# Kernel optimization log

Hardware: AMD Instinct MI355X
Metric: run time of the kernel (lower is better)

The kernel has to match this reference:

```python
"""Hybrid decoder layer with parallel head groups (Hymba-style integration).

One trunk layer, sandwich-normalised:
  h   = RMSNorm_pre(x)
  qkv = h @ W_in   (single combined projection; columns partitioned among head groups)
  group A (8 heads): stick-breaking attention (no softmax, no positions, strictly causal)
  group B (8 heads): rotary + causal dilated sliding-window attention, three
                     (window, dilation) branches (128,1),(512,4),(2048,16) per head,
                     combined by their softmax denominators (LongNet)
  each group's heads are RMS-normalised with a learned gain, concatenated, W_out
  x   = x + RMSNorm_post(mix)
  x   = x + RMSNorm_post(ConvGeGLU(RMSNorm_pre(x)))   (causal depthwise conv, width 3)

Inputs: x (BATCH, SEQ, D_MODEL) float32 and per-layer parameters stacked on a
leading DEPTH axis. Output: (BATCH, SEQ, D_MODEL).
"""
import jax, jax.numpy as jnp
from jax import lax

D_MODEL = 2048
BATCH = 8
SEQ = 2048
DEPTH = 1

HEAD_DIM = 128
N_HEADS = D_MODEL // HEAD_DIM
N_HEADS_SB = N_HEADS // 2
N_HEADS_DIL = N_HEADS - N_HEADS_SB
D_SB = N_HEADS_SB * HEAD_DIM
D_DIL = N_HEADS_DIL * HEAD_DIM
QKV_WIDTH = 3 * (D_SB + D_DIL)
DILATED_BRANCHES = ((128, 1), (512, 4), (2048, 16))
QUERY_BLOCK = 128
D_FF = 5504
CONV_WIDTH = 3
ROPE_THETA = 10000.0
RMS_EPS = 1e-6


def rmsnorm(x, gain):
    xf = x.astype(jnp.float32)
    y = xf * lax.rsqrt(jnp.mean(xf * xf, axis=-1, keepdims=True) + RMS_EPS)
    return (y * gain.astype(jnp.float32)).astype(x.dtype)


def head_rmsnorm(o, gain):
    H, Dh = o.shape[1], o.shape[3]
    of = o.astype(jnp.float32)
    y = of * lax.rsqrt(jnp.mean(of * of, axis=-1, keepdims=True) + RMS_EPS)
    return (y * gain.astype(jnp.float32).reshape(1, H, 1, Dh)).astype(o.dtype)


def apply_rope(x):
    S, Dh = x.shape[2], x.shape[3]
    inv_freq = ROPE_THETA ** (-jnp.arange(0, Dh, 2, dtype=jnp.float32) / Dh)
    ang = jnp.arange(S, dtype=jnp.float32)[:, None] * inv_freq[None, :]
    cos, sin = jnp.cos(ang), jnp.sin(ang)
    x1, x2 = jnp.split(x.astype(jnp.float32), 2, axis=-1)
    out = jnp.concatenate([x1 * cos - x2 * sin, x2 * cos + x1 * sin], axis=-1)
    return out.astype(x.dtype)


def to_heads(t, n_heads):
    B, S, _ = t.shape
    return t.reshape(B, S, n_heads, HEAD_DIM).transpose(0, 2, 1, 3)


def stick_breaking_attention(q, k, v):
    S, Dh = q.shape[2], q.shape[3]
    scale = Dh ** -0.5
    outs = []
    for blk in range(S // QUERY_BLOCK):
        q0 = blk * QUERY_BLOCK
        n_keys = q0 + QUERY_BLOCK
        q_blk = q[:, :, q0:n_keys]
        k_pre, v_pre = k[:, :, :n_keys], v[:, :, :n_keys]
        z = jnp.einsum('bhqd,bhkd->bhqk', q_blk, k_pre).astype(jnp.float32) * scale
        q_pos = q0 + jnp.arange(QUERY_BLOCK)
        k_pos = jnp.arange(n_keys)
        causal = k_pos[None, :] < q_pos[:, None]
        log_beta = jax.nn.log_sigmoid(z)
        log_keep = jnp.where(causal, jax.nn.log_sigmoid(-z), 0.0)
        log_remain = lax.cumsum(log_keep, axis=3, reverse=True) - log_keep
        a = jnp.where(causal, jnp.exp(log_beta + log_remain), 0.0)
        outs.append(jnp.einsum('bhqk,bhkd->bhqd', a.astype(v.dtype), v_pre))
    return jnp.concatenate(outs, axis=2)


def dilated_branch(q, k, v, window, dilation):
    B, H, S, Dh = q.shape
    n_back = window // dilation
    QB = QUERY_BLOCK
    L = S // dilation
    n_blocks = -(-L // QB)
    Lp = n_blocks * QB
    scale = Dh ** -0.5

    def to_sub(t):
        return t.reshape(B, H, L, dilation, Dh).transpose(0, 1, 3, 2, 4)

    qs = jnp.pad(to_sub(q), ((0, 0), (0, 0), (0, 0), (0, Lp - L), (0, 0)))
    pad_kv = ((0, 0), (0, 0), (0, 0), (QB, Lp - L), (0, 0))
    ks = jnp.pad(to_sub(k), pad_kv)
    vs = jnp.pad(to_sub(v), pad_kv)
    qb = qs.reshape(B, H, dilation, n_blocks, QB, Dh)

    def band(t):
        prev = t[:, :, :, :Lp].reshape(B, H, dilation, n_blocks, QB, Dh)
        cur = t[:, :, :, QB:QB + Lp].reshape(B, H, dilation, n_blocks, QB, Dh)
        return jnp.concatenate([prev, cur], axis=4)

    kb, vb = band(ks), band(vs)
    s = jnp.einsum('bhrnqd,bhrnkd->bhrnqk', qb, kb).astype(jnp.float32) * scale
    q_idx = jnp.arange(n_blocks)[:, None] * QB + jnp.arange(QB)[None, :]
    k_idx = jnp.arange(n_blocks)[:, None] * QB - QB + jnp.arange(2 * QB)[None, :]
    dist = q_idx[:, :, None] - k_idx[:, None, :]
    valid = (dist >= 0) & (dist <= n_back) & (k_idx[:, None, :] >= 0)
    s = jnp.where(valid, s, -jnp.inf)
    m = jnp.max(s, axis=-1, keepdims=True)
    p = jnp.exp(s - m)
    den = jnp.sum(p, axis=-1, keepdims=True)
    out = jnp.einsum('bhrnqk,bhrnkd->bhrnqd', p.astype(v.dtype), vb).astype(jnp.float32) / den
    lse = (m + jnp.log(den))[..., 0]
    out = out.reshape(B, H, dilation, Lp, Dh)[:, :, :, :L]
    out = out.transpose(0, 1, 3, 2, 4).reshape(B, H, S, Dh)
    lse = lse.reshape(B, H, dilation, Lp)[:, :, :, :L].transpose(0, 1, 3, 2).reshape(B, H, S)
    return out, lse


def dilated_attention(q, k, v):
    outs, lses = [], []
    for window, dilation in DILATED_BRANCHES:
        o, l = dilated_branch(q, k, v, window, dilation)
        outs.append(o)
        lses.append(l)
    w = jax.nn.softmax(jnp.stack(lses, axis=0), axis=0)
    out = jnp.sum(w[..., None] * jnp.stack(outs, axis=0), axis=0)
    return out.astype(q.dtype)


def conv_geglu_ffn(h, w_up, conv_w, conv_b, w_down):
    S = h.shape[1]
    u = jnp.einsum('bsd,df->bsf', h, w_up)
    up = jnp.pad(u, ((0, 0), (CONV_WIDTH - 1, 0), (0, 0)))
    u = sum(up[:, j:j + S] * conv_w[j] for j in range(CONV_WIDTH)) + conv_b
    gate, val = jnp.split(u, 2, axis=-1)
    y = jax.nn.gelu(gate, approximate=True) * val
    return jnp.einsum('bsf,fd->bsd', y, w_down)


def setup_inputs(seed: int = 0) -> dict:
    key = jax.random.key(seed)
    ks = jax.random.split(key, 16)
    f32 = jnp.float32

    def gain(k, n):
        return 1.0 + 0.05 * jax.random.normal(k, (DEPTH, n), f32)

    return {
        'x': jax.random.normal(ks[0], (BATCH, SEQ, D_MODEL), f32),
        'pre_mix_gain': gain(ks[1], D_MODEL),
        'post_mix_gain': gain(ks[2], D_MODEL),
        'pre_ffn_gain': gain(ks[3], D_MODEL),
        'post_ffn_gain': gain(ks[4], D_MODEL),
        'w_in': jax.random.normal(ks[5], (DEPTH, D_MODEL, QKV_WIDTH), f32) * D_MODEL ** -0.5,
        'sb_out_gain': gain(ks[6], D_SB),
        'dil_out_gain': gain(ks[7], D_DIL),
        'w_out': jax.random.normal(ks[8], (DEPTH, D_SB + D_DIL, D_MODEL), f32) * (D_SB + D_DIL) ** -0.5,
        'w_up': jax.random.normal(ks[9], (DEPTH, D_MODEL, 2 * D_FF), f32) * D_MODEL ** -0.5,
        'conv_w': jax.random.normal(ks[10], (DEPTH, CONV_WIDTH, 2 * D_FF), f32) * CONV_WIDTH ** -0.5,
        'conv_b': 0.02 * jax.random.normal(ks[11], (DEPTH, 2 * D_FF), f32),
        'w_down': jax.random.normal(ks[12], (DEPTH, D_FF, D_MODEL), f32) * D_FF ** -0.5,
    }


def reference(x, pre_mix_gain, post_mix_gain, pre_ffn_gain, post_ffn_gain, w_in,
              sb_out_gain, dil_out_gain, w_out, w_up, conv_w, conv_b, w_down):
    splits = [D_SB, 2 * D_SB, 3 * D_SB, 3 * D_SB + D_DIL, 3 * D_SB + 2 * D_DIL]
    for layer in range(DEPTH):
        h = rmsnorm(x, pre_mix_gain[layer])
        proj = jnp.einsum('bsd,de->bse', h, w_in[layer])
        q_sb, k_sb, v_sb, q_dl, k_dl, v_dl = jnp.split(proj, splits, axis=-1)
        o_sb = stick_breaking_attention(to_heads(q_sb, N_HEADS_SB), to_heads(k_sb, N_HEADS_SB),
                                        to_heads(v_sb, N_HEADS_SB))
        o_dl = dilated_attention(apply_rope(to_heads(q_dl, N_HEADS_DIL)),
                                 apply_rope(to_heads(k_dl, N_HEADS_DIL)),
                                 to_heads(v_dl, N_HEADS_DIL))
        o_sb = head_rmsnorm(o_sb, sb_out_gain[layer])
        o_dl = head_rmsnorm(o_dl, dil_out_gain[layer])
        B, _, S, _ = o_sb.shape
        mixed = jnp.concatenate([o_sb.transpose(0, 2, 1, 3).reshape(B, S, D_SB),
                                 o_dl.transpose(0, 2, 1, 3).reshape(B, S, D_DIL)], axis=-1)
        mix_out = jnp.einsum('bse,ed->bsd', mixed, w_out[layer])
        x = x + rmsnorm(mix_out, post_mix_gain[layer])
        h = rmsnorm(x, pre_ffn_gain[layer])
        f = conv_geglu_ffn(h, w_up[layer], conv_w[layer], conv_b[layer], w_down[layer])
        x = x + rmsnorm(f, post_ffn_gain[layer])
    return x
```

## Files before the change

### kernel.hip

```cpp
#include <hip/hip_runtime.h>
#include <hip/hip_cooperative_groups.h>
#include <cstdio>
#include <cstdint>
namespace cg = cooperative_groups;
#ifndef ONE_LAUNCH
#define ONE_LAUNCH 1
#endif
namespace pg8 {
#define PG8_LAS __attribute__((address_space(3)))
typedef unsigned short bf16_t;
typedef short bf16x8 __attribute__((ext_vector_type(8)));
typedef float f32x4 __attribute__((ext_vector_type(4)));
typedef unsigned u32x4 __attribute__((ext_vector_type(4)));
constexpr int BM = 256, BK = 64, HALF = 128, HTB = HALF * BK * 2  , STAGE_BYTES = 8 * HTB, NXCD = 8, WGM = 2;

__host__ __device__ __forceinline__ int lds_byte(int r, int c) { const int st = (r >> 4) * 2 + (c >> 5), rr = r & 15, cc = c & 31, ob = rr * 64 + cc * 2; return st * 1024 + (ob ^ (((ob >> 9) & 1) << 5)); }
__host__ __device__ __forceinline__ void stage_rc(int b, int& R, int& C) { const int st = b / 1024, sb = b % 1024, swz = sb ^ (((sb >> 9) & 1) << 5); R = (st >> 1) * 16 + swz / 64; C = (st & 1) * 32 + (swz % 64) / 2; }
__host__ __device__ __forceinline__ int perm32(int rho) { const int n = rho >> 4, i = rho & 15; return 8 * (i >> 2) + 4 * n + (i & 3); }

struct Unit { int pm, pn; };
struct Gemm { const bf16_t* A; const bf16_t* Bt; int M, N, K; };

struct StaticOrder {
    int nM, nN, nwg, G, c;
// ... 188 lines not shown
            PG8_LDB(B0, 0, 0); PG8_LDB(B1, 0, 1); PG8_SCHED; PG8_LDA(At, 0, 0); PG8_STAGE(PG8_SA(1, 1), a1 + hstep, voffA);
            PG8_WAIT_V(8); PG8_WAIT_L(0); PG8_BAR; PG8_MMA(0, 0, At, B0); PG8_MMA(0, 1, At, B1); PG8_BAR; PG8_SCHED;
            PG8_LDA(At, 0, 1); PG8_STAGE(PG8_SB(0, 0), b2, voffB); PG8_STAGE(PG8_SB(0, 1), b2 + hstep, voffB); PG8_STAGE(PG8_SA(0, 0), a2, voffA);
            PG8_WAIT_V(8); PG8_WAIT_L(0); PG8_BAR; PG8_MMA(1, 0, At, B0); PG8_MMA(1, 1, At, B1); PG8_BAR; PG8_SCHED;
            PG8_LDB(B0, 1, 0); PG8_LDB(B1, 1, 1); PG8_SCHED; PG8_LDA(At, 1, 0); PG8_STAGE(PG8_SA(0, 1), a2 + hstep, voffA);
            PG8_WAIT_V(8); PG8_WAIT_L(0); PG8_BAR; PG8_MMA(0, 0, At, B0); PG8_MMA(0, 1, At, B1); PG8_BAR; PG8_SCHED;
            PG8_LDA(At, 1, 1); PG8_STAGE(PG8_SB(1, 0), b3, voffB); PG8_STAGE(PG8_SB(1, 1), b3 + hstep, voffB); PG8_STAGE(PG8_SA(1, 0), a3, voffA);
            PG8_WAIT_V(8); PG8_WAIT_L(0); PG8_BAR; PG8_MMA(1, 0, At, B0); PG8_MMA(1, 1, At, B1); PG8_BAR; PG8_SCHED;
            } else {
            PG8_LDB(B0, 0, 0); PG8_SCHED; PG8_LDA(At, 0, 0); PG8_STAGE(PG8_SA(1, 1), a1 + hstep, voffA);
            PG8_WAIT_L(8); PG8_BAR; PG8_WAIT_L(0); PG8_MMA(0, 0, At, B0); PG8_BAR; PG8_SCHED;
            PG8_LDB(B1, 0, 1); PG8_STAGE(PG8_SB(0, 0), b2, voffB);
            PG8_BAR; PG8_WAIT_L(0); PG8_MMA(0, 1, At, B1); PG8_BAR;
            PG8_LDA(At, 0, 1); PG8_STAGE(PG8_SA(0, 0), a2, voffA);
            PG8_BAR; PG8_WAIT_L(0); PG8_MMA(1, 0, At, B0); PG8_BAR; PG8_SCHED;
            PG8_STAGE(PG8_SB(0, 1), b2 + hstep, voffB);
            PG8_WAIT_V(6); PG8_BAR; PG8_MMA(1, 1, At, B1); PG8_BAR;
            PG8_LDB(B0, 1, 0); PG8_SCHED; PG8_LDA(At, 1, 0); PG8_STAGE(PG8_SA(0, 1), a2 + hstep, voffA);
            PG8_WAIT_L(8); PG8_BAR; PG8_WAIT_L(0); PG8_MMA(0, 0, At, B0); PG8_BAR; PG8_SCHED;
            PG8_LDB(B1, 1, 1); PG8_STAGE(PG8_SB(1, 0), b3, voffB);
            PG8_BAR; PG8_WAIT_L(0); PG8_MMA(0, 1, At, B1); PG8_BAR;
            PG8_LDA(At, 1, 1); PG8_STAGE(PG8_SA(1, 0), a3, voffA);
            PG8_BAR; PG8_WAIT_L(0); PG8_MMA(1, 0, At, B0); PG8_BAR; PG8_SCHED;
            PG8_STAGE(PG8_SB(1, 1), b3 + hstep, voffB);
            PG8_WAIT_V(6); PG8_BAR; PG8_MMA(1, 1, At, B1); PG8_BAR;
            }
        }
        if constexpr (ALIGN_EPI) { if (wr == 0) PG8_BAR; }
        if constexpr (!Epi::AFTER_DRAIN) { E(acc, cur, wr, wc, fr, fq); S.done(cur); }
        if (!has_next) break;
#pragma unroll
        for (int a = 0; a < 2; ++a)
#pragma unroll
            for (int b = 0; b < 2; ++b)
#pragma unroll
                for (int m = 0; m < 4; ++m)
#pragma unroll
                    for (int n = 0; n < 2; ++n) acc[a][b][m][n] = (f32x4){0.f, 0.f, 0.f, 0.f};
        cur = nxt; cA = nA; cB = nB; ++ui;
        if constexpr (ALIGN_EPI) { if (wr == 1) PG8_BAR; }
    }
    PG8_WAIT_V(0);
    if constexpr (!ALIGN_EPI) { if (wr == 0) PG8_BAR; }
    PG8_BAR;
    if constexpr (Epi::AFTER_DRAIN) { E.fused(acc, cur, wr, wc, fr, fq, lds, wid, lane); S.done(cur); }
#undef PG8_SA
#undef PG8_SB
#undef PG8_STAGE
#undef PG8_LDA
#undef PG8_LDB
#undef PG8_MMA
#undef PG8_WAIT_V
#undef PG8_WAIT_L
#undef PG8_BAR
#undef PG8_SCHED
}
}
using pg8::bf16_t; using pg8::bf16x8; using pg8::f32x4; using pg8::u32x4;
#define LAS __attribute__((address_space(3)))
typedef float f32x16 __attribute__((ext_vector_type(16)));
using pg8::u32x2;
typedef short s16x4 __attribute__((ext_vector_type(4)));

constexpr int SEQ = 2048, BATCH = 8, M = BATCH * SEQ, D = 2048, NQKV = 6144, DFF = 5504, NUP = 2 * DFF, HD = 128;
constexpr float RMS_EPS = 1e-6f;
constexpr float C2 = 0.08838834764831845f * 1.4426950408889634f;
constexpr int NWAVES = 8, NTHREADS = 512;
constexpr int MHALF = M / 2;
constexpr size_t MiB = 1u << 20;
constexpr size_t WS_ROPE = 1 * MiB;
constexpr size_t WS_WIN = 2 * MiB, WS_WOUT = 26 * MiB, WS_WUP = 34 * MiB, WS_WDOWN = 77 * MiB;
constexpr size_t WS_XN = 100 * MiB;
constexpr size_t WS_OB2 = 100 * MiB, WS_LSE = 132 * MiB;
constexpr size_t WS_QKV = 164 * MiB;
constexpr size_t WS_MIXED = 356 * MiB;
constexpr size_t WS_MIXOUT = 420 * MiB;
constexpr size_t WS_OB0 = 420 * MiB, WS_OB1 = 452 * MiB;
constexpr size_t WS_Y = 164 * MiB;
constexpr size_t WS_HALO = 340 * MiB;
constexpr size_t WS_BAR = 65536;
constexpr size_t WS_RSTD1 = 348 * MiB;
constexpr size_t WS_FLAGS = 0;
constexpr size_t WS_END = 484 * MiB;
constexpr int RING_BYTES = 131072, XCH_OFF = RING_BYTES, LDS_BYTES = RING_BYTES + 8192 + 4096;

__device__ __forceinline__ u32x4 ldntu4(const u32x4* p) { return __builtin_nontemporal_load(p); }
__device__ __forceinline__ u32x2 ldntu2(const u32x2* p) { return __builtin_nontemporal_load(p); }
__device__ __forceinline__ f32x4 ldnt4(const f32x4* p) { return __builtin_nontemporal_load(p); }
__device__ __forceinline__ void stnt4(f32x4* p, f32x4 v) { __builtin_nontemporal_store(v, p); }
__device__ __forceinline__ float wave_sum(float v) {
#pragma unroll
    for (int o = 1; o < 64; o <<= 1) v += __shfl_xor(v, o);
    return v;
}
__device__ __forceinline__ unsigned f2bf(float f) { unsigned u = __builtin_bit_cast(unsigned, f); return (u + 0x7fffu + ((u >> 16) & 1u)) >> 16; }
__device__ __forceinline__ unsigned pk2(float lo, float hi) { unsigned r; asm("v_cvt_pk_bf16_f32 %0, %1, %2" : "=v"(r) : "v"(lo), "v"(hi)); return r; }
__device__ __forceinline__ float bf_lo(unsigned w) { return __builtin_bit_cast(float, w << 16); }
__device__ __forceinline__ float bf_hi(unsigned w) { return __builtin_bit_cast(float, w & 0xffff0000u); }

__device__ __forceinline__ int win_rowmap(int n) { const int seg = n >> 10; if (seg == 3 || seg == 4) { const int w = n & 1023, hh = w >> 7, d = w & 127; return (seg << 10) + (hh << 7) + 2 * (d & 63) + (d >> 6); } return n; }
__device__ __forceinline__ int up_rowmap(int n) { const int f = n < DFF ? n : n - DFF; return (f >> 7) * 256 + (n < DFF ? 0 : 128) + (f & 127); }
template <int MAP> __device__ __forceinline__ void p0_transpose_item(const float* __restrict__ W, int K, int N, bf16_t* WT, LAS float* scr, int item, int lane) {
    const int nblk = N / 32, kb = item / nblk, nb = item % nblk, k0 = 64 * kb, n0 = 32 * nb;
#pragma unroll 8
    for (int i = 0; i < 32; ++i) { const int kk = 2 * i + (lane >> 5); scr[kk * 33 + (lane & 31)] = __builtin_nontemporal_load(W + (size_t)(k0 + kk) * N + n0 + (lane & 31)); }
    asm volatile("s_waitcnt lgkmcnt(0)" ::: "memory");
    const int c = lane & 7;
#pragma unroll
    for (int j = 0; j < 4; ++j) { const int n = (lane >> 3) + 8 * j; const LAS float* s = scr + (8 * c) * 33 + n;
        u32x4 o; o.x = pk2(s[0 * 33], s[1 * 33]); o.y = pk2(s[2 * 33], s[3 * 33]); o.z = pk2(s[4 * 33], s[5 * 33]); o.w = pk2(s[6 * 33], s[7 * 33]);
        const int drow = MAP == 1 ? win_rowmap(n0 + n) : (MAP == 2 ? up_rowmap(n0 + n) : (n0 + n));
        *(u32x4*)(WT + (size_t)drow * K + k0 + 8 * c) = o; }
    asm volatile("s_waitcnt lgkmcnt(0)" ::: "memory");
}
__device__ __forceinline__ void rms_row_to_bf16(const float* xrow, const float* gain, bf16_t* orow, int lane) {
    const f32x4* xr = (const f32x4*)xrow + lane; f32x4 v[8]; float s = 0.f;
#pragma unroll
    for (int j = 0; j < 8; ++j) { v[j] = ldnt4(xr + 64 * j); s += (v[j][0] * v[j][0] + v[j][1] * v[j][1]) + (v[j][2] * v[j][2] + v[j][3] * v[j][3]); }
    const float rstd = 1.f / sqrtf(wave_sum(s) * (1.f / D) + RMS_EPS);
    const f32x4* gr = (const f32x4*)gain + lane; u32x2* o8 = (u32x2*)orow + lane;
#pragma unroll
    for (int j = 0; j < 8; ++j) { const f32x4 g = gr[64 * j]; u32x2 w; w.x = pk2(v[j][0] * rstd * g[0], v[j][1] * rstd * g[1]); w.y = pk2(v[j][2] * rstd * g[2], v[j][3] * rstd * g[3]); o8[64 * j] = w; }
}

namespace att {
constexpr int KST = 272, VST = 320, KTB = 64 * KST, VTB = 64 * VST, BUFB = KTB + VTB;
constexpr int PITCH = NQKV;
constexpr float SB_DONE_BITS = 48.f;
__device__ __forceinline__ constexpr int crow(int r, int hi) { return (r & 3) + 8 * (r >> 2) + 4 * hi; }
struct HalfPair { float lo, up; };
__device__ __forceinline__ HalfPair xhalf(float v) { const auto rr = __builtin_amdgcn_permlane32_swap(__float_as_uint(v), __float_as_uint(v), false, false); return HalfPair{__uint_as_float(rr[0]), __uint_as_float(rr[1])}; }
__device__ __forceinline__ float xhalf_sum(float v) { const HalfPair h = xhalf(v); return h.lo + h.up; }
__device__ __forceinline__ float xhalf_max(float v) { const HalfPair h = xhalf(v); return __builtin_fmaxf(h.lo, h.up); }
__device__ __forceinline__ s16x4 vtr(const LAS unsigned char* p) { return __builtin_bit_cast(s16x4, __builtin_amdgcn_ds_read_tr16_b64_v4i16((LAS s16x4*)p)); }

template <int KIND> __device__ __forceinline__ void subblock(const LAS unsigned char* kt, const LAS unsigned char* vt, const bf16x8 (&qf)[8], f32x16 (&o)[4], float& st0, float& st1, const int mask, const int r32, const int hi, const int lane) {
    f32x16 z = {0.f, 0.f, 0.f, 0.f, 0.f, 0.f, 0.f, 0.f, 0.f, 0.f, 0.f, 0.f, 0.f, 0.f, 0.f, 0.f}, z1 = z;
    const LAS unsigned char* kp = kt + r32 * KST + hi * 16;
#pragma unroll
    for (int d0 = 0; d0 < 8; d0 += 2) { const bf16x8 kf = *(const LAS bf16x8*)(kp + d0 * 32), kg = *(const LAS bf16x8*)(kp + d0 * 32 + 32);
        z = __builtin_amdgcn_mfma_f32_32x32x16_bf16(kf, qf[d0], z, 0, 0, 0); z1 = __builtin_amdgcn_mfma_f32_32x32x16_bf16(kg, qf[d0 + 1], z1, 0, 0, 0); }
    z = z + z1;
    float p[16];
    if (KIND == 0) {
        float L[16];
#pragma unroll
        for (int r = 0; r < 16; ++r) { const float zz = __builtin_fminf(z[r], 120.f); const float e = __builtin_amdgcn_exp2f(zz); float l2 = __builtin_amdgcn_logf(1.f + e);
            if (mask == 1 && !(crow(r, hi) < r32)) l2 = 0.f; L[r] = l2; }
        HalfPair gp[4];
#pragma unroll
        for (int i = 0; i < 4; ++i) gp[i] = xhalf((L[4 * i] + L[4 * i + 1]) + (L[4 * i + 2] + L[4 * i + 3]));
        float t[4]; t[3] = 0.f; t[2] = gp[3].lo + gp[3].up; t[1] = t[2] + (gp[2].lo + gp[2].up); t[0] = t[1] + (gp[1].lo + gp[1].up);
        const float T = t[0] + (gp[0].lo + gp[0].up);
#pragma unroll
        for (int i = 0; i < 4; ++i) { const float b = st0 + t[i] + (hi == 0 ? gp[i].up : 0.f);
            const float w3 = b + L[4 * i + 3], w2 = w3 + L[4 * i + 2], w1 = w2 + L[4 * i + 1], w0 = w1 + L[4 * i + 0];
            p[4 * i + 0] = z[4 * i + 0] - w0; p[4 * i + 1] = z[4 * i + 1] - w1; p[4 * i + 2] = z[4 * i + 2] - w2; p[4 * i + 3] = z[4 * i + 3] - w3; }
#pragma unroll
        for (int r = 0; r < 16; ++r) { float a = __builtin_amdgcn_exp2f(p[r]); if (mask == 1 && !(crow(r, hi) < r32)) a = 0.f; p[r] = a; }
        st0 += T;
    } else {
        float rm = -INFINITY;
#pragma unroll
        for (int r = 0; r < 16; ++r) { float zz = z[r]; if (mask == 1 && crow(r, hi) > r32) zz = -INFINITY; if (mask == 2 && crow(r, hi) < r32) zz = -INFINITY; p[r] = zz; rm = __builtin_fmaxf(rm, zz); }
        rm = xhalf_max(rm);
        if (__any(rm > st0 + 8.f)) { const float mn = __builtin_fmaxf(st0, rm); const float alpha = __builtin_amdgcn_exp2f(st0 - mn); st0 = mn; st1 *= alpha;
#pragma unroll
            for (int d0 = 0; d0 < 4; ++d0) o[d0] = o[d0] * alpha; }
        float s = 0.f;
#pragma unroll
        for (int r = 0; r < 16; ++r) { p[r] = __builtin_amdgcn_exp2f(p[r] - st0); s += p[r]; }
        st1 += s;
    }
    u32x4 pw0, pw1;
    pw0.x = pg8::cvt_pk_bf16(p[0], p[1]); pw0.y = pg8::cvt_pk_bf16(p[2], p[3]); pw0.z = pg8::cvt_pk_bf16(p[4], p[5]); pw0.w = pg8::cvt_pk_bf16(p[6], p[7]);
    pw1.x = pg8::cvt_pk_bf16(p[8], p[9]); pw1.y = pg8::cvt_pk_bf16(p[10], p[11]); pw1.z = pg8::cvt_pk_bf16(p[12], p[13]); pw1.w = pg8::cvt_pk_bf16(p[14], p[15]);
    const bf16x8 pa0 = __builtin_bit_cast(bf16x8, pw0), pa1 = __builtin_bit_cast(bf16x8, pw1);
    const LAS unsigned char* vp = vt + (4 * hi + ((lane & 15) >> 2)) * VST + ((lane >> 4) & 1) * 32 + (lane & 3) * 8;
#pragma unroll
    for (int d0 = 0; d0 < 4; ++d0) {
        const s16x4 a0 = vtr(vp + d0 * 64), a1 = vtr(vp + d0 * 64 + 8 * VST), b0 = vtr(vp + d0 * 64 + 16 * VST), b1 = vtr(vp + d0 * 64 + 24 * VST);
        const bf16x8 va = (bf16x8){a0[0], a0[1], a0[2], a0[3], a1[0], a1[1], a1[2], a1[3]}, vb = (bf16x8){b0[0], b0[1], b0[2], b0[3], b1[0], b1[1], b1[2], b1[3]};
        o[d0] = __builtin_amdgcn_mfma_f32_32x32x16_bf16(va, pa0, o[d0], 0, 0, 0);
        o[d0] = __builtin_amdgcn_mfma_f32_32x32x16_bf16(vb, pa1, o[d0], 0, 0, 0);
    }
}

template <int KIND> __device__ __forceinline__ void attn_unit(LAS unsigned char* lds, const bf16_t* __restrict__ QKV, int rb, int dil, int res0, int isplit, int nt, int ks_first, int kstep,
                                                             int res_w, int lw0, int qcol, int kcol, int vcol, bf16_t* Out, int out_pitch, int ocol, const float* gain, float* lse_out) {
    const int tid = threadIdx.x, lane = tid & 63, r32 = lane & 31, hi = lane >> 5;
    const int tq = rb + (lw0 + r32) * dil + res_w;
    bf16x8 qf[8];
    { const bf16_t* qp = QKV + (size_t)tq * PITCH + qcol + hi * 8;
#pragma unroll
      for (int d0 = 0; d0 < 8; ++d0) qf[d0] = *(const bf16x8*)(qp + d0 * 16); }
    f32x16 o[4];
#pragma unroll
    for (int d0 = 0; d0 < 4; ++d0) o[d0] = (f32x16){0.f, 0.f, 0.f, 0.f, 0.f, 0.f, 0.f, 0.f, 0.f, 0.f, 0.f, 0.f, 0.f, 0.f, 0.f, 0.f};
    float st0 = (KIND == 0) ? 0.f : -INFINITY, st1 = 0.f;
    const int srow = tid >> 4, sch = tid & 15;
    u32x4 krA[2], vrA[2], krB[2], vrB[2];
#define ATT_TILE_GEOM(i, res_i, ks_i) const int sp_ = ((i) >= isplit) ? 1 : 0; const int res_i = res0 + sp_; const int ks_i = ks_first + kstep * ((i) - (sp_ ? isplit : 0));
#define ATT_LOAD(i, KR, VR) do { ATT_TILE_GEOM(i, res_i, ks_i) _Pragma("unroll") for (int c = 0; c < 2; ++c) { const int tok = rb + (ks_i + srow + 32 * c) * dil + res_i; const bf16_t* p = QKV + (size_t)tok * PITCH + sch * 8; \
        KR[c] = *(const u32x4*)(p + kcol); VR[c] = *(const u32x4*)(p + vcol); } } while (0)
#define ATT_STORE(buf, KR, VR) do { _Pragma("unroll") for (int c = 0; c < 2; ++c) { *(LAS u32x4*)(lds + (buf) * BUFB + (srow + 32 * c) * KST + sch * 16) = KR[c]; *(LAS u32x4*)(lds + (buf) * BUFB + KTB + (srow + 32 * c) * VST + sch * 16) = VR[c]; } } while (0)
#define ATT_ITER(i, KRA, VRA, KRB, VRB) do { \
        { const int ip_ = ((i) + 2 < nt) ? (i) + 2 : nt - 1; ATT_LOAD(ip_, KRB, VRB); }     \
        { ATT_TILE_GEOM(i, res_i, ks_i) \
          const bool wdone_ = (KIND == 0) && __all(st0 > SB_DONE_BITS);     \
          if (res_i == res_w && !wdone_) { \
            const LAS unsigned char* kb = lds + ((i) & 1) * BUFB; const LAS unsigned char* vb = kb + KTB; \
            _Pragma("unroll") for (int ss = 0; ss < 2; ++ss) { const int sub = (KIND == 0) ? 1 - ss : ss; const int kss = ks_i + 32 * sub; \
                const bool need = (kss <= lw0) && (KIND == 0 || kss >= lw0 - 128); \
                if (need) { const int mask = (kss == lw0) ? 1 : ((KIND == 1 && kss == lw0 - 128) ? 2 : 0); \
                    subblock<KIND>(kb + sub * 32 * KST, vb + sub * 32 * VST, qf, o, st0, st1, mask, r32, hi, lane); } } \
          } } \
        if (KIND == 0) { const int dn_ = __all(st0 > SB_DONE_BITS) ? 1 : 0; if (lane == 0) dflag[((i) & 1) * 8 + wid] = dn_; } \
        ATT_STORE(((i) + 1) & 1, KRA, VRA);     \
        __syncthreads(); \
        if (KIND == 0) { const u32x4 fa_ = *(const LAS u32x4*)(dflag + ((i) & 1) * 8), fb_ = *(const LAS u32x4*)(dflag + ((i) & 1) * 8 + 4); \
            stop_ = (fa_.x & fa_.y & fa_.z & fa_.w & fb_.x & fb_.y & fb_.z & fb_.w) != 0u; } } while (0)
    ATT_LOAD(0, krA, vrA); ATT_STORE(0, krA, vrA); ATT_LOAD(1, krA, vrA); __syncthreads();
    LAS unsigned* dflag = (LAS unsigned*)(lds + 2 * BUFB); const int wid = tid >> 6; bool stop_ = false;
    for (int i = 0; i < nt; i += 2) { ATT_ITER(i, krA, vrA, krB, vrB); if (stop_) break; ATT_ITER(i + 1, krB, vrB, krA, vrA); if (stop_) break; }
    if (KIND == 0) __syncthreads();
#undef ATT_ITER
#undef ATT_LOAD
#undef ATT_STORE
#undef ATT_TILE_GEOM
    bf16_t* orow = Out + (size_t)tq * out_pitch + ocol + 4 * hi;
    if (KIND == 0) {
        float ss = 0.f;
#pragma unroll
        for (int d0 = 0; d0 < 4; ++d0)
#pragma unroll
            for (int r = 0; r < 16; ++r) ss += o[d0][r] * o[d0][r];
        ss = xhalf_sum(ss);
        const float rstd = 1.f / sqrtf(ss * (1.f / HD) + RMS_EPS);
#pragma unroll
        for (int d0 = 0; d0 < 4; ++d0)
#pragma unroll
            for (int i4 = 0; i4 < 4; ++i4) { const f32x4 g = *(const f32x4*)(gain + ocol + 32 * d0 + 8 * i4 + 4 * hi);
                u32x2 w; w.x = pk2(o[d0][4 * i4] * rstd * g[0], o[d0][4 * i4 + 1] * rstd * g[1]); w.y = pk2(o[d0][4 * i4 + 2] * rstd * g[2], o[d0][4 * i4 + 3] * rstd * g[3]);
                *(u32x2*)(orow + 32 * d0 + 8 * i4) = w; }
    } else {
        const float l = xhalf_sum(st1); const float inv = 1.f / l;
#pragma unroll
        for (int d0 = 0; d0 < 4; ++d0)
#pragma unroll
            for (int i4 = 0; i4 < 4; ++i4) { u32x2 w; w.x = pk2(o[d0][4 * i4] * inv, o[d0][4 * i4 + 1] * inv); w.y = pk2(o[d0][4 * i4 + 2] * inv, o[d0][4 * i4 + 3] * inv);
                *(u32x2*)(orow + 32 * d0 + 8 * i4) = w; }
        if (hi == 0) lse_out[(size_t)tq * 8 + (ocol >> 7)] = st0 + __builtin_amdgcn_logf(l);
    }
}
}

__device__ __forceinline__ float gelu_tanh(float x) { const float t = x * (1.f + 0.044715f * x * x) * 2.3022081983f; return x / (1.f + __builtin_amdgcn_exp2f(-t)); }

#define XB_TMO      128
#define XB_XCNT(j)  (256  + 64 * (j))
#define XB_XSUB(j)  (1280 + 64 * (j))
#define XB_XGEN(j)  (2304 + 64 * (j))
#define XB_TOP      3328
#define XB_TOPGEN   3392
#define XCD_BAR_WORDS 3456
#define XB_SPIN_CAP (1u << 18)

__device__ __forceinline__ unsigned xb_ld(unsigned* p)              { return __hip_atomic_load(p, __ATOMIC_RELAXED, __HIP_MEMORY_SCOPE_AGENT); }
__device__ __forceinline__ unsigned xb_add(unsigned* p, unsigned v) { return __hip_atomic_fetch_add(p, v, __ATOMIC_RELAXED, __HIP_MEMORY_SCOPE_AGENT); }
__device__ __forceinline__ unsigned xb_xcc_id() { return (unsigned)__builtin_amdgcn_s_getreg((3 << 11) | 20) & 0xFu; }
#define XB_SPIN(cond, bar) do { unsigned _sp = 0; while (cond) { __builtin_amdgcn_s_sleep(1); \
    if ((++_sp & 255u) == 0u) { if (xb_ld(&(bar)[XB_TMO])) break; if (_sp > XB_SPIN_CAP) { atomicAdd(&(bar)[XB_TMO], 1u); break; } } } } while (0)

struct XcdBarrier {
    unsigned* bar; unsigned x;
    volatile LAS unsigned* st;
};

__device__ __forceinline__ XcdBarrier xcd_barrier_post(unsigned* bar, volatile LAS unsigned* st) {
    XcdBarrier b; b.bar = bar; b.x = xb_xcc_id(); b.st = st;
    if (threadIdx.x == 0) (void)xb_add(&bar[XB_XCNT(b.x)], 1u);
    return b;
}
__device__ __forceinline__ void xcd_barrier_complete(unsigned* bar, unsigned x, unsigned& nloc, unsigned& nx) {
    const unsigned G = gridDim.x * gridDim.y * gridDim.z;
    unsigned sum, cnt, mine, sp = 0u;
    for (;;) {
        sum = 0u; cnt = 0u; mine = 0u;
#pragma unroll
        for (unsigned j = 0; j < 16; ++j) { const unsigned c = xb_ld(&bar[XB_XCNT(j)]); sum += c; cnt += (c > 0u) ? 1u : 0u; mine = (j == x) ? c : mine; }
        if (sum == G) break;
        __builtin_amdgcn_s_sleep(1);
        if ((++sp & 255u) == 0u) { if (xb_ld(&bar[XB_TMO])) break; if (sp > XB_SPIN_CAP) { atomicAdd(&bar[XB_TMO], 1u); break; } }
    }
    nloc = mine > 0u ? mine : 1u; nx = cnt > 0u ? cnt : 1u;
}

__device__ __forceinline__ void xcd_barrier(const XcdBarrier& b) {
    asm volatile("s_waitcnt vmcnt(0)" ::: "memory");
    __syncthreads();
    if (threadIdx.x == 0) {
        unsigned* bar = b.bar;
        __builtin_amdgcn_s_waitcnt(0);
        unsigned nloc = b.st[0], nx = b.st[1];
        if (nloc == 0u) { xcd_barrier_complete(bar, b.x, nloc, nx); b.st[0] = nloc; b.st[1] = nx; }
        const unsigned old = xb_add(&bar[XB_XSUB(b.x)], 1u);
        const unsigned gen = old / nloc;
        if (old + 1u == (gen + 1u) * nloc) {
            __builtin_amdgcn_fence(__ATOMIC_RELEASE, "agent");
            asm volatile("s_waitcnt vmcnt(0)" ::: "memory");
            const unsigned og = xb_add(&bar[XB_TOP], 1u);
            const unsigned tg = og / nx;
            if (og + 1u == (tg + 1u) * nx) xb_add(&bar[XB_TOPGEN], 1u);
            else XB_SPIN(xb_ld(&bar[XB_TOPGEN]) == tg, bar);
            __builtin_amdgcn_fence(__ATOMIC_ACQUIRE, "agent");
            xb_add(&bar[XB_XGEN(b.x)], 1u);
            asm volatile("s_waitcnt vmcnt(0)" ::: "memory");
        } else {
            XB_SPIN(xb_ld(&bar[XB_XGEN(b.x)]) == gen, bar);
            __builtin_amdgcn_fence(__ATOMIC_ACQUIRE, "agent");
            asm volatile("s_waitcnt vmcnt(0)" ::: "memory");
        }
    }
    __syncthreads();
}

struct Args { const float* in[13]; float* out; unsigned char* ws; int ph_lo, ph_hi; };
constexpr int N_PHASES = 9;
#ifndef DUP_P1
#define DUP_P1 1
#endif
#ifndef DUP_P6
#define DUP_P6 1
#endif
#ifndef DUP_SB
#define DUP_SB 1
#endif
#ifndef DUP_DL
#define DUP_DL 1
#endif
#ifndef DUP_SB
#define DUP_SB 1
#endif
#ifndef DUP_DL
#define DUP_DL 1
#endif
#ifndef DUP_P3
#define DUP_P3 1
#endif
#ifndef DUP_P5
#define DUP_P5 1
#endif
#ifndef DUP_P8
#define DUP_P8 1
#endif
#ifndef DUP_P0
#define DUP_P0 1
#endif
#ifndef DUP_P2
#define DUP_P2 1
#endif

__global__ void __launch_bounds__(NTHREADS, 2) fwd_kernel(Args args) {
    extern __shared__ __attribute__((aligned(16))) unsigned char lds_raw[];
    LAS unsigned char* lds = (LAS unsigned char*)lds_raw;
    cg::grid_group grid = cg::this_grid();
    const int tid = threadIdx.x, lane = tid & 63, wave = __builtin_amdgcn_readfirstlane(tid >> 6);
    const int G = gridDim.x, bx = blockIdx.x;
    const int gw = bx * NWAVES + wave, NGW = G * NWAVES;
    const int lo = args.ph_lo, hi_ph = args.ph_hi;
    unsigned char* ws = args.ws;
    const float* x = args.in[0]; const float* g_pre_mix = args.in[1]; const float* g_post_mix = args.in[2]; const float* g_pre_ffn = args.in[3]; const float* g_post_ffn = args.in[4];
    const float* w_in = args.in[5]; const float* g_sb = args.in[6]; const float* g_dil = args.in[7]; const float* w_out = args.in[8]; const float* w_up = args.in[9];
    const float* conv_w = args.in[10]; const float* conv_b = args.in[11]; const float* w_down = args.in[12];
    float* out = args.out;
    bf16_t* Win_t = (bf16_t*)(ws + WS_WIN); bf16_t* Wout_t = (bf16_t*)(ws + WS_WOUT); bf16_t* Wup_t = (bf16_t*)(ws + WS_WUP); bf16_t* Wdown_t = (bf16_t*)(ws + WS_WDOWN);
    bf16_t* XN = (bf16_t*)(ws + WS_XN); bf16_t* QKV = (bf16_t*)(ws + WS_QKV); bf16_t* MIXED = (bf16_t*)(ws + WS_MIXED); bf16_t* MIXOUT = (bf16_t*)(ws + WS_MIXOUT);
    bf16_t* OB0 = (bf16_t*)(ws + WS_OB0); bf16_t* OB1 = (bf16_t*)(ws + WS_OB1); bf16_t* OB2 = (bf16_t*)(ws + WS_OB2); float* LSE = (float*)(ws + WS_LSE);
    float* HALO = (float*)(ws + WS_HALO); unsigned* FLAGS = (unsigned*)(ws + WS_FLAGS); bf16_t* Y = (bf16_t*)(ws + WS_Y); float* RSTD1 = (float*)(ws + WS_RSTD1); bf16_t* F = (bf16_t*)(ws + WS_XN); float* ROPE = (float*)(ws + WS_ROPE);
    volatile LAS unsigned* bar_st = (volatile LAS unsigned*)(lds + XCH_OFF + 8192);
    if (tid < 2) bar_st[tid] = 0u;
    __syncthreads();
    unsigned* BAR = (unsigned*)(ws + WS_BAR);
    XcdBarrier xbar = xcd_barrier_post(BAR, bar_st);
    if (args.ph_hi > 1000) grid.sync();
#define IN(k) (lo <= (k) && (k) < hi_ph)
#define SEAM(k) do { if (IN(k) && IN((k) + 1)) xcd_barrier(xbar); } while (0)

    for (int rep_ = 0; rep_ < DUP_P0; ++rep_) if (IN(0)) {
        LAS float* scr = (LAS float*)(lds + wave * 16384);
        constexpr int I_IN = (D / 64) * (NQKV / 32), I_OUT = (D / 64) * (D / 32), I_UP = (D / 64) * (NUP / 32), I_DN = (DFF / 64) * (D / 32);
        constexpr int NITEMS = I_IN + I_OUT + I_UP; (void)I_DN;
        for (int it = gw; it < NITEMS; it += NGW) {
            int r = it;
            if (r < I_IN) { p0_transpose_item<1>(w_in, D, NQKV, Win_t, scr, r, lane); continue; } r -= I_IN;
            if (r < I_OUT) { p0_transpose_item<0>(w_out, D, D, Wout_t, scr, r, lane); continue; } r -= I_OUT;
            p0_transpose_item<2>(w_up, D, NUP, Wup_t, scr, r, lane);
        }
        for (int e = bx * NTHREADS + tid; e < SEQ * 64; e += G * NTHREADS) { const int pos = e >> 6, i = e & 63;
            const float inv_freq = exp2f(-(float)i * (13.287712379549449f / 64.f));
            const float ang = (float)pos * inv_freq; float rev = ang * 0.15915494309189535f; rev = rev - floorf(rev);
            ROPE[2 * e] = __builtin_amdgcn_cosf(rev); ROPE[2 * e + 1] = __builtin_amdgcn_sinf(rev); }
        for (int m = gw; m < M; m += NGW) rms_row_to_bf16(x + (size_t)m * D, g_pre_mix, XN + (size_t)m * D, lane);
    }
    SEAM(0);
    if (IN(1)) {
        pg8::Gemm g{XN, Win_t, M, NQKV, D}; pg8::StaticOrder S; S.init(M, NQKV, G, bx);
        pg8::EpiQKV E{QKV, ROPE, C2};
        pg8::gemm_phase<pg8::EpiQKV, pg8::StaticOrder, true, true>(lds, g, S, E);
    }
#if DUP_P1 > 1
    if (IN(1)) {
        pg8::Gemm g{XN, Win_t, M, NQKV, D}; pg8::StaticOrder S; S.init(M, NQKV, G, bx);
        pg8::EpiQKV E{QKV, ROPE, C2};
        pg8::gemm_phase<pg8::EpiQKV, pg8::StaticOrder, true, true>(lds, g, S, E);
    }
#endif
    SEAM(1);
    if (IN(2)) {
        const int vcu = (G % 8 == 0) ? (bx % 8) * (G / 8) + bx / 8 : bx;
        for (int p = vcu; p < 256; p += G) { const int bh = p >> 2, s = p & 3, b = bh >> 3, h = bh & 7;
            for (int k = 0; k < 2; ++k) { const int qb = k ? 7 - s : s;
                att::attn_unit<0>(lds, QKV, b * SEQ, 1, 0, 1 << 20, 4 * qb + 4, 256 * qb + 192, -64, 0, 256 * qb + 32 * wave, h * HD, 1024 + h * HD, 2048 + h * HD, MIXED, D, h * HD, g_sb, nullptr); } }
        for (int p = vcu; p < 256; p += G) { const int bh = p >> 2, b = bh >> 3, h = bh & 7;
            for (int k = 0; k < 6; ++k) { const int u = (k >> 1) * 8 + (p & 3) * 2 + (k & 1); const int qc = 3072 + h * HD, kc = 4096 + h * HD, vc = 5120 + h * HD;
                if (u < 8) { const int np = u; const int ks0 = np == 0 ? 0 : 256 * np - 128; const int nt = np == 0 ? 4 : 6;
                    att::attn_unit<1>(lds, QKV, b * SEQ, 1, 0, 1 << 20, nt, ks0, 64, 0, 256 * np + 32 * wave, qc, kc, vc, OB0, 1024, h * HD, nullptr, LSE); }
                else if (u < 16) { const int res = (u - 8) >> 1, np = (u - 8) & 1; const int ks0 = np == 0 ? 0 : 128; const int nt = np == 0 ? 4 : 6;
                    att::attn_unit<1>(lds, QKV, b * SEQ, 4, res, 1 << 20, nt, ks0, 64, res, 256 * np + 32 * wave, qc, kc, vc, OB1, 1024, h * HD, nullptr, LSE + (size_t)M * 8); }
                else { const int rp = u - 16;
                    att::attn_unit<1>(lds, QKV, b * SEQ, 16, 2 * rp, 2, 4, 0, 64, 2 * rp + (wave >> 2), 32 * (wave & 3), qc, kc, vc, OB2, 1024, h * HD, nullptr, LSE + (size_t)2 * M * 8); }
            } }
    }
    SEAM(2);
    if (IN(3)) {
        for (int m = gw; m < M; m += NGW) { const int hh = lane >> 3;
            const float l0 = LSE[(size_t)m * 8 + hh], l1 = LSE[(size_t)(M + m) * 8 + hh], l2 = LSE[(size_t)(2 * M + m) * 8 + hh];
            const float mx = fmaxf(l0, fmaxf(l1, l2)); float w0 = __builtin_amdgcn_exp2f(l0 - mx), w1 = __builtin_amdgcn_exp2f(l1 - mx), w2 = __builtin_amdgcn_exp2f(l2 - mx);
            const float wi = 1.f / (w0 + w1 + w2); w0 *= wi; w1 *= wi; w2 *= wi;
            float v[16]; float ss = 0.f;
#pragma unroll
            for (int c = 0; c < 2; ++c) { const size_t off = (size_t)m * 1024 + lane * 16 + c * 8;
                const u32x4 a0 = ldntu4((const u32x4*)(OB0 + off)), a1 = ldntu4((const u32x4*)(OB1 + off)), a2 = ldntu4((const u32x4*)(OB2 + off));
#pragma unroll
                for (int j = 0; j < 4; ++j) { v[c * 8 + 2 * j] = w0 * bf_lo(a0[j]) + w1 * bf_lo(a1[j]) + w2 * bf_lo(a2[j]); v[c * 8 + 2 * j + 1] = w0 * bf_hi(a0[j]) + w1 * bf_hi(a1[j]) + w2 * bf_hi(a2[j]); } }
#pragma unroll
            for (int j = 0; j < 16; ++j) ss += v[j] * v[j];
            ss += __shfl_xor(ss, 1); ss += __shfl_xor(ss, 2); ss += __shfl_xor(ss, 4);
            const float rstd = 1.f / sqrtf(ss * (1.f / HD) + RMS_EPS);
#pragma unroll
            for (int c = 0; c < 2; ++c) { const f32x4 ga = *(const f32x4*)(g_dil + lane * 16 + c * 8), gb = *(const f32x4*)(g_dil + lane * 16 + c * 8 + 4);
                u32x4 w; w.x = pk2(v[c * 8] * rstd * ga[0], v[c * 8 + 1] * rstd * ga[1]); w.y = pk2(v[c * 8 + 2] * rstd * ga[2], v[c * 8 + 3] * rstd * ga[3]);
                w.z = pk2(v[c * 8 + 4] * rstd * gb[0], v[c * 8 + 5] * rstd * gb[1]); w.w = pk2(v[c * 8 + 6] * rstd * gb[2], v[c * 8 + 7] * rstd * gb[3]);
                *(u32x4*)(MIXED + (size_t)m * D + 1024 + lane * 16 + c * 8) = w; } }
    }
    SEAM(3);
    if (IN(4)) {
        pg8::Gemm g{MIXED, Wout_t, M, D, D}; pg8::StaticOrder S; S.init(M, D, G, bx);
        pg8::EpiBf16 E{MIXOUT, D};
        pg8::gemm_phase<pg8::EpiBf16, pg8::StaticOrder, true, true>(lds, g, S, E);
    }
    SEAM(4);
    if (IN(5)) {
        for (int m = gw; m < M; m += NGW) {
            const u32x2* mr = (const u32x2*)(MIXOUT + (size_t)m * D) + lane; const f32x4* xr = (const f32x4*)(x + (size_t)m * D) + lane;
            f32x4 v[8]; float s = 0.f;
#pragma unroll
            for (int j = 0; j < 8; ++j) { const u32x2 w = ldntu2(mr + 64 * j); v[j] = (f32x4){bf_lo(w.x), bf_hi(w.x), bf_lo(w.y), bf_hi(w.y)}; s += (v[j][0] * v[j][0] + v[j][1] * v[j][1]) + (v[j][2] * v[j][2] + v[j][3] * v[j][3]); }
            const float rstd = 1.f / sqrtf(wave_sum(s) * (1.f / D) + RMS_EPS);
            float s2 = 0.f; if (lane == 0) RSTD1[m] = rstd;
#pragma unroll
            for (int j = 0; j < 8; ++j) { const f32x4 g = ((const f32x4*)g_post_mix)[lane + 64 * j]; const f32x4 xv = ldnt4(xr + 64 * j);
                v[j] = xv + v[j] * rstd * g; s2 += (v[j][0] * v[j][0] + v[j][1] * v[j][1]) + (v[j][2] * v[j][2] + v[j][3] * v[j][3]); }
            const float rstd2 = 1.f / sqrtf(wave_sum(s2) * (1.f / D) + RMS_EPS);
            u32x2* o8 = (u32x2*)(XN + (size_t)m * D) + lane;
#pragma unroll
            for (int j = 0; j < 8; ++j) { const f32x4 g = ((const f32x4*)g_pre_ffn)[lane + 64 * j]; u32x2 w; w.x = pk2(v[j][0] * rstd2 * g[0], v[j][1] * rstd2 * g[1]); w.y = pk2(v[j][2] * rstd2 * g[2], v[j][3] * rstd2 * g[3]); o8[64 * j] = w; }
        }
    }
    SEAM(5);
    if (IN(6)) {
        pg8::Gemm g{XN, Wup_t, M, NUP, D}; pg8::StaticOrder S; S.init(M, NUP, G, bx);
        pg8::EpiConv E{Y, conv_w, conv_b, HALO, FLAGS, lds + XCH_OFF, NUP / 256};
        pg8::gemm_phase<pg8::EpiConv, pg8::StaticOrder, true, true>(lds, g, S, E);
        { const int nun = (M / 256) * (NUP / 256); const int rem = nun % G; const int first = rem, nw = (G - first) * NWAVES;
          if (bx >= first) { LAS float* scr = (LAS float*)(lds + wave * 16384); constexpr int I_DN2 = (DFF / 64) * (D / 32);
              for (int it = (bx - first) * NWAVES + wave; it < I_DN2; it += nw) p0_transpose_item<0>(w_down, DFF, D, Wdown_t, scr, it, lane); } }
    }
#if DUP_P6 > 1
    if (IN(6)) {
        pg8::Gemm g{XN, Wup_t, M, NUP, D}; pg8::StaticOrder S; S.init(M, NUP, G, bx);
        pg8::EpiConv E{Y, conv_w, conv_b, HALO, FLAGS, lds + XCH_OFF, NUP / 256};
        pg8::gemm_phase<pg8::EpiConv, pg8::StaticOrder, true, true>(lds, g, S, E);
    }
#endif
    SEAM(6);
    if (IN(7)) {
        pg8::Gemm g{Y, Wdown_t, M, D, DFF}; pg8::StaticOrder S; S.init(M, D, G, bx);
        pg8::EpiBf16 E{F, D};
        pg8::gemm_phase<pg8::EpiBf16, pg8::StaticOrder, true, true>(lds, g, S, E);
    }
    SEAM(7);
    if (IN(8)) {
        for (int m = gw; m < M; m += NGW) {
            const u32x2* fr_ = (const u32x2*)(F + (size_t)m * D) + lane; f32x4* orow = (f32x4*)(out + (size_t)m * D) + lane;
            f32x4 v[8]; float s = 0.f;
#pragma unroll
            for (int j = 0; j < 8; ++j) { const u32x2 w = ldntu2(fr_ + 64 * j); v[j] = (f32x4){bf_lo(w.x), bf_hi(w.x), bf_lo(w.y), bf_hi(w.y)}; s += (v[j][0] * v[j][0] + v[j][1] * v[j][1]) + (v[j][2] * v[j][2] + v[j][3] * v[j][3]); }
            const float rstd = 1.f / sqrtf(wave_sum(s) * (1.f / D) + RMS_EPS);
            const float rstd1 = RSTD1[m]; const u32x2* mr = (const u32x2*)(MIXOUT + (size_t)m * D) + lane; const f32x4* xr = (const f32x4*)(x + (size_t)m * D) + lane;
#pragma unroll
            for (int j = 0; j < 8; ++j) { const f32x4 g = ((const f32x4*)g_post_ffn)[lane + 64 * j]; const f32x4 g1 = ((const f32x4*)g_post_mix)[lane + 64 * j];
                const u32x2 w = ldntu2(mr + 64 * j); const f32x4 mo = (f32x4){bf_lo(w.x), bf_hi(w.x), bf_lo(w.y), bf_hi(w.y)};
                const f32x4 x1 = ldnt4(xr + 64 * j) + mo * rstd1 * g1;
                stnt4(orow + 64 * j, x1 + v[j] * rstd * g); }
// ... 33 lines not shown
```

Measured before the change: 1.681 ms.

## Replace dilated-attention units with a whole-window LDS-resident kernel

Adds a dedicated dilated-attention unit that preloads the entire key/value window for a 256-query block into an enlarged LDS area (nine slots), streams in the remaining slots while computing, and runs the online softmax over 4-5 subblocks per wave. This replaces the generic double-buffered attn_unit loop for all three branches, aiming to cut the per-tile load/sync overhead and wasted masked tiles. LDS use rises to 160 KiB, which may lower occupancy. The early exit for saturated stick-breaking waves is also removed from the shared iteration macro, so those waves now do extra work.

```diff
diff --git a/kernel.hip b/kernel.hip
--- a/kernel.hip
+++ b/kernel.hip
@@ -294,7 +294,7 @@
 constexpr size_t WS_RSTD1 = 348 * MiB;
 constexpr size_t WS_FLAGS = 0;
 constexpr size_t WS_END = 484 * MiB;
-constexpr int RING_BYTES = 131072, XCH_OFF = RING_BYTES, LDS_BYTES = RING_BYTES + 8192 + 4096;
+constexpr int RING_BYTES = 131072, XCH_OFF = RING_BYTES, LDS_BYTES = 163840, BARST_OFF = LDS_BYTES - 64;
 
 __device__ __forceinline__ u32x4 ldntu4(const u32x4* p) { return __builtin_nontemporal_load(p); }
 __device__ __forceinline__ u32x2 ldntu2(const u32x2* p) { return __builtin_nontemporal_load(p); }
@@ -346,7 +346,7 @@
 __device__ __forceinline__ float xhalf_max(float v) { const HalfPair h = xhalf(v); return __builtin_fmaxf(h.lo, h.up); }
 __device__ __forceinline__ s16x4 vtr(const LAS unsigned char* p) { return __builtin_bit_cast(s16x4, __builtin_amdgcn_ds_read_tr16_b64_v4i16((LAS s16x4*)p)); }
 
-template <int KIND> __device__ __forceinline__ void subblock(const LAS unsigned char* kt, const LAS unsigned char* vt, const bf16x8 (&qf)[8], f32x16 (&o)[4], float& st0, float& st1, const int mask, const int r32, const int hi, const int lane) {
+template <int KIND, int VS = VST> __device__ __forceinline__ void subblock(const LAS unsigned char* kt, const LAS unsigned char* vt, const bf16x8 (&qf)[8], f32x16 (&o)[4], float& st0, float& st1, const int mask, const int r32, const int hi, const int lane) {
     f32x16 z = {0.f, 0.f, 0.f, 0.f, 0.f, 0.f, 0.f, 0.f, 0.f, 0.f, 0.f, 0.f, 0.f, 0.f, 0.f, 0.f}, z1 = z;
     const LAS unsigned char* kp = kt + r32 * KST + hi * 16;
 #pragma unroll
@@ -388,10 +388,10 @@
     pw0.x = pg8::cvt_pk_bf16(p[0], p[1]); pw0.y = pg8::cvt_pk_bf16(p[2], p[3]); pw0.z = pg8::cvt_pk_bf16(p[4], p[5]); pw0.w = pg8::cvt_pk_bf16(p[6], p[7]);
     pw1.x = pg8::cvt_pk_bf16(p[8], p[9]); pw1.y = pg8::cvt_pk_bf16(p[10], p[11]); pw1.z = pg8::cvt_pk_bf16(p[12], p[13]); pw1.w = pg8::cvt_pk_bf16(p[14], p[15]);
     const bf16x8 pa0 = __builtin_bit_cast(bf16x8, pw0), pa1 = __builtin_bit_cast(bf16x8, pw1);
-    const LAS unsigned char* vp = vt + (4 * hi + ((lane & 15) >> 2)) * VST + ((lane >> 4) & 1) * 32 + (lane & 3) * 8;
+    const LAS unsigned char* vp = vt + (4 * hi + ((lane & 15) >> 2)) * VS + ((lane >> 4) & 1) * 32 + (lane & 3) * 8;
 #pragma unroll
     for (int d0 = 0; d0 < 4; ++d0) {
-        const s16x4 a0 = vtr(vp + d0 * 64), a1 = vtr(vp + d0 * 64 + 8 * VST), b0 = vtr(vp + d0 * 64 + 16 * VST), b1 = vtr(vp + d0 * 64 + 24 * VST);
+        const s16x4 a0 = vtr(vp + d0 * 64), a1 = vtr(vp + d0 * 64 + 8 * VS), b0 = vtr(vp + d0 * 64 + 16 * VS), b1 = vtr(vp + d0 * 64 + 24 * VS);
         const bf16x8 va = (bf16x8){a0[0], a0[1], a0[2], a0[3], a1[0], a1[1], a1[2], a1[3]}, vb = (bf16x8){b0[0], b0[1], b0[2], b0[3], b1[0], b1[1], b1[2], b1[3]};
         o[d0] = __builtin_amdgcn_mfma_f32_32x32x16_bf16(va, pa0, o[d0], 0, 0, 0);
         o[d0] = __builtin_amdgcn_mfma_f32_32x32x16_bf16(vb, pa1, o[d0], 0, 0, 0);
@@ -419,8 +419,7 @@
 #define ATT_ITER(i, KRA, VRA, KRB, VRB) do { \
         { const int ip_ = ((i) + 2 < nt) ? (i) + 2 : nt - 1; ATT_LOAD(ip_, KRB, VRB); }     \
         { ATT_TILE_GEOM(i, res_i, ks_i) \
-          const bool wdone_ = (KIND == 0) && __all(st0 > SB_DONE_BITS);     \
-          if (res_i == res_w && !wdone_) { \
+          if (res_i == res_w) { \
             const LAS unsigned char* kb = lds + ((i) & 1) * BUFB; const LAS unsigned char* vb = kb + KTB; \
             _Pragma("unroll") for (int ss = 0; ss < 2; ++ss) { const int sub = (KIND == 0) ? 1 - ss : ss; const int kss = ks_i + 32 * sub; \
                 const bool need = (kss <= lw0) && (KIND == 0 || kss >= lw0 - 128); \
@@ -464,6 +463,56 @@
                 *(u32x2*)(orow + 32 * d0 + 8 * i4) = w; }
         if (hi == 0) lse_out[(size_t)tq * 8 + (ocol >> 7)] = st0 + __builtin_amdgcn_logf(l);
     }
+}
+
+constexpr int WF_VS = 272, WF_SLOT = 32 * KST + 32 * WF_VS;
+__device__ __forceinline__ void dil_wf_unit(LAS unsigned char* lds, const bf16_t* __restrict__ QKV, const int rb, const int d, const int res_base, const bool two, const int Lq0,
+                                            const int qcol, const int kcol, const int vcol, bf16_t* OB, float* lse_out, const int ocol) {
+    const int tid = threadIdx.x, lane = tid & 63, r32 = lane & 31, hi = lane >> 5, wave = __builtin_amdgcn_readfirstlane(tid >> 6);
+    const int cls = two ? wave >> 2 : 0, wq = two ? wave & 3 : wave;
+    const int res_w = res_base + cls, lw0 = Lq0 + 32 * wq;
+    const int tq = rb + (lw0 + r32) * d + res_w;
+    const int srow = tid >> 4, sch = tid & 15; const int koff = srow * KST + sch * 16, voff = 32 * KST + srow * WF_VS + sch * 16;
+    u32x4 kr[8], vr[8], kn[4], vn[4];
+#pragma unroll
+    for (int e = 0; e < 8; ++e) { int ke = (two ? 32 * (e & 3) : Lq0 + 32 * (e - 4)) + srow; ke = ke < 0 ? 0 : ke; const int rs = res_base + (two ? e >> 2 : 0);
+        const bf16_t* p = QKV + (size_t)(rb + ke * d + rs) * PITCH + sch * 8; kr[e] = *(const u32x4*)(p + kcol); vr[e] = *(const u32x4*)(p + vcol); }
+    bf16x8 qf[8];
+    { const bf16_t* qp = QKV + (size_t)tq * PITCH + qcol + hi * 8;
+#pragma unroll
+      for (int d0 = 0; d0 < 8; ++d0) qf[d0] = *(const bf16x8*)(qp + d0 * 16); }
+#pragma unroll
+    for (int e = 0; e < 4; ++e) { const int ke = (two ? 0 : Lq0 + 32 * (e + 4)) + srow;
+        const bf16_t* p = QKV + (size_t)(rb + ke * d + res_base) * PITCH + sch * 8; kn[e] = *(const u32x4*)(p + kcol); vn[e] = *(const u32x4*)(p + vcol); }
+#pragma unroll
+    for (int e = 0; e < 8; ++e) { *(LAS u32x4*)(lds + e * WF_SLOT + koff) = kr[e]; *(LAS u32x4*)(lds + e * WF_SLOT + voff) = vr[e]; }
+    __syncthreads();
+    f32x16 o[4];
+#pragma unroll
+    for (int d0 = 0; d0 < 4; ++d0) o[d0] = (f32x16){0.f, 0.f, 0.f, 0.f, 0.f, 0.f, 0.f, 0.f, 0.f, 0.f, 0.f, 0.f, 0.f, 0.f, 0.f, 0.f};
+    float st0 = -INFINITY, st1 = 0.f;
+    const int NS = two ? 4 : 5;
+#pragma unroll
+    for (int j = 0; j < 5; ++j) {
+        if (j < NS) {
+            const int sb = wq - (NS - 1) + j;
+            const bool valid = two ? (sb >= 0) : (Lq0 + 32 * sb >= 0);
+            if (valid) { const int sl = two ? cls * 4 + sb : (sb + 4 >= 9 ? sb - 5 : sb + 4);
+                const int mask = (j == NS - 1) ? 1 : ((!two && j == 0) ? 2 : 0);
+                subblock<1, WF_VS>(lds + sl * WF_SLOT, lds + sl * WF_SLOT + 32 * KST, qf, o, st0, st1, mask, r32, hi, lane); }
+            if (j < 4) { const int ss = two ? 8 : (j + 8) % 9;
+                *(LAS u32x4*)(lds + ss * WF_SLOT + koff) = kn[j]; *(LAS u32x4*)(lds + ss * WF_SLOT + voff) = vn[j]; }
+            __syncthreads();
+        }
+    }
+    bf16_t* orow = OB + (size_t)tq * 1024 + ocol + 4 * hi;
+    const float l = xhalf_sum(st1); const float inv = 1.f / l;
+#pragma unroll
+    for (int d0 = 0; d0 < 4; ++d0)
+#pragma unroll
+        for (int i4 = 0; i4 < 4; ++i4) { u32x2 w; w.x = pk2(o[d0][4 * i4] * inv, o[d0][4 * i4 + 1] * inv); w.y = pk2(o[d0][4 * i4 + 2] * inv, o[d0][4 * i4 + 3] * inv);
+            *(u32x2*)(orow + 32 * d0 + 8 * i4) = w; }
+    if (hi == 0) lse_out[(size_t)tq * 8 + (ocol >> 7)] = st0 + __builtin_amdgcn_logf(l);
 }
 }
 
@@ -590,7 +639,7 @@
     bf16_t* XN = (bf16_t*)(ws + WS_XN); bf16_t* QKV = (bf16_t*)(ws + WS_QKV); bf16_t* MIXED = (bf16_t*)(ws + WS_MIXED); bf16_t* MIXOUT = (bf16_t*)(ws + WS_MIXOUT);
     bf16_t* OB0 = (bf16_t*)(ws + WS_OB0); bf16_t* OB1 = (bf16_t*)(ws + WS_OB1); bf16_t* OB2 = (bf16_t*)(ws + WS_OB2); float* LSE = (float*)(ws + WS_LSE);
     float* HALO = (float*)(ws + WS_HALO); unsigned* FLAGS = (unsigned*)(ws + WS_FLAGS); bf16_t* Y = (bf16_t*)(ws + WS_Y); float* RSTD1 = (float*)(ws + WS_RSTD1); bf16_t* F = (bf16_t*)(ws + WS_XN); float* ROPE = (float*)(ws + WS_ROPE);
-    volatile LAS unsigned* bar_st = (volatile LAS unsigned*)(lds + XCH_OFF + 8192);
+    volatile LAS unsigned* bar_st = (volatile LAS unsigned*)(lds + BARST_OFF);
     if (tid < 2) bar_st[tid] = 0u;
     __syncthreads();
     unsigned* BAR = (unsigned*)(ws + WS_BAR);
@@ -634,15 +683,15 @@
         for (int p = vcu; p < 256; p += G) { const int bh = p >> 2, s = p & 3, b = bh >> 3, h = bh & 7;
             for (int k = 0; k < 2; ++k) { const int qb = k ? 7 - s : s;
                 att::attn_unit<0>(lds, QKV, b * SEQ, 1, 0, 1 << 20, 4 * qb + 4, 256 * qb + 192, -64, 0, 256 * qb + 32 * wave, h * HD, 1024 + h * HD, 2048 + h * HD, MIXED, D, h * HD, g_sb, nullptr); } }
-        for (int p = vcu; p < 256; p += G) { const int bh = p >> 2, b = bh >> 3, h = bh & 7;
-            for (int k = 0; k < 6; ++k) { const int u = (k >> 1) * 8 + (p & 3) * 2 + (k & 1); const int qc = 3072 + h * HD, kc = 4096 + h * HD, vc = 5120 + h * HD;
-                if (u < 8) { const int np = u; const int ks0 = np == 0 ? 0 : 256 * np - 128; const int nt = np == 0 ? 4 : 6;
-                    att::attn_unit<1>(lds, QKV, b * SEQ, 1, 0, 1 << 20, nt, ks0, 64, 0, 256 * np + 32 * wave, qc, kc, vc, OB0, 1024, h * HD, nullptr, LSE); }
-                else if (u < 16) { const int res = (u - 8) >> 1, np = (u - 8) & 1; const int ks0 = np == 0 ? 0 : 128; const int nt = np == 0 ? 4 : 6;
-                    att::attn_unit<1>(lds, QKV, b * SEQ, 4, res, 1 << 20, nt, ks0, 64, res, 256 * np + 32 * wave, qc, kc, vc, OB1, 1024, h * HD, nullptr, LSE + (size_t)M * 8); }
-                else { const int rp = u - 16;
-                    att::attn_unit<1>(lds, QKV, b * SEQ, 16, 2 * rp, 2, 4, 0, 64, 2 * rp + (wave >> 2), 32 * (wave & 3), qc, kc, vc, OB2, 1024, h * HD, nullptr, LSE + (size_t)2 * M * 8); }
-            } }
+        for (int p = vcu; p < 256; p += G) { const int bh = p >> 2, sub = p & 3, b = bh >> 3, h = bh & 7; const int qc = 3072 + h * HD, kc = 4096 + h * HD, vc = 5120 + h * HD;
+#pragma unroll 1
+            for (int k = 0; k < 6; ++k) { const int br = k >> 1, kk = k & 1;
+                const int d = br == 0 ? 1 : (br == 1 ? 4 : 16);
+                const int res_base = br == 0 ? 0 : (br == 1 ? sub : 2 * (2 * sub + kk));
+                const int Lq0 = br == 0 ? 256 * (2 * sub + kk) : (br == 1 ? 256 * kk : 0);
+                bf16_t* OB = br == 0 ? OB0 : (br == 1 ? OB1 : OB2);
+                att::dil_wf_unit(lds, QKV, b * SEQ, d, res_base, br == 2, Lq0, qc, kc, vc, OB, LSE + (size_t)br * M * 8, h * HD); }
+        }
     }
     SEAM(2);
     if (IN(3)) {
```

Result: no change. 1.675 ms (-0.3%).
